# Optimization experiments

Hardware: AMD Instinct MI355X
Metric: run time of the kernel (lower is better)

## Reference

```python
"""Hybrid bidirectional encoder trunk: DEPTH layers of parallel head groups (Hymba-style).

Each layer computes x + W_out( concat[DiffAttn(h), NeighAttn2D(h)] * silu(gate) ), where h = RMSNorm(x).
One combined input projection produces the q/k/v columns of both head groups plus a SiLU gate of
the full mixing width. A final RMSNorm is applied after the stack.

Inputs:
  x        (BATCH, SEQ, D_MODEL)
  norm_g   (DEPTH, D_MODEL)            pre-norm gains
  w_in     (DEPTH, D_MODEL, IN_WIDTH)  combined input projection
  w_out    (DEPTH, D_MIX, D_MODEL)     combined output projection
  lam_q1, lam_k1, lam_q2, lam_k2 (DEPTH, DA_HEAD_DIM)  differential-attention lambda vectors
  subln_g  (DEPTH, 2*DA_HEAD_DIM)      per-head RMSNorm gain of differential attention
  rpb      (DEPTH, NA_HEADS, 2*NA_ROWS_MAX-1, 2*NA_COLS-1)  2-D relative position bias
  final_g  (D_MODEL,)
Output: (BATCH, SEQ, D_MODEL)
"""
import math
import jax, jax.numpy as jnp
from jax import lax
import numpy as np

D_MODEL = 1024
BATCH = 8
SEQ = 2048
DEPTH = 4

GRID_W = 64
D_MIX = D_MODEL
DA_HEAD_DIM = 64
DA_WIDTH = D_MIX // 2
DA_HEADS = DA_WIDTH // (2 * DA_HEAD_DIM)
NA_HEAD_DIM = 64
NA_WIDTH = D_MIX - DA_WIDTH
NA_HEADS = NA_WIDTH // NA_HEAD_DIM
NA_ROWS_MAX = 8
NA_COLS = 16
NA_COL_BLOCK = 16
NA_KEY_COLS = NA_COL_BLOCK + NA_COLS
Q_BLOCK = 128
RMS_EPS = 1e-6
SPLITS = (DA_WIDTH, DA_WIDTH, DA_WIDTH, NA_WIDTH, NA_WIDTH, NA_WIDTH, D_MIX)
IN_WIDTH = sum(SPLITS)


def rms_norm(x, g):
    xf = x.astype(jnp.float32)
    y = xf * lax.rsqrt(jnp.mean(xf * xf, axis=-1, keepdims=True) + RMS_EPS)
    return (y * g.astype(jnp.float32)).astype(x.dtype)


def alibi_slopes(n_heads):
    return jnp.asarray(2.0 ** (-8.0 * np.arange(1, n_heads + 1) / n_heads), dtype=jnp.float32)


def diff_attention(q, k, v, lam, lam_init, subln_g):
    B, S, H, _, dh = q.shape
    nb = S // Q_BLOCK
    qb = q.reshape(B, nb, Q_BLOCK, H, 2, dh).transpose(1, 0, 2, 3, 4, 5)
    slopes = alibi_slopes(H)
    kpos = jnp.arange(S)
    scale = dh ** -0.5

    def block(args):
        qi, i = args
        s = jnp.einsum('bqhcd,bkhcd->bhcqk', qi, k,
                       preferred_element_type=jnp.float32) * scale
        qpos = i * Q_BLOCK + jnp.arange(Q_BLOCK)
        dist = jnp.abs(qpos[:, None] - kpos[None, :]).astype(jnp.float32)
        s = s - slopes[None, :, None, None, None] * dist[None, None, None]
        p = jax.nn.softmax(s, axis=-1)
        a = p[:, :, 0] - lam * p[:, :, 1]
        return jnp.einsum('bhqk,bkhe->bqhe', a.astype(v.dtype), v)

    o = lax.map(block, (qb, jnp.arange(nb)))
    o = o.transpose(1, 0, 2, 3, 4).reshape(B, S, H, 2 * dh)
    o = rms_norm(o, subln_g) * (1.0 - lam_init)
    return o.reshape(B, S, H * 2 * dh)


def neighbourhood_attention(q, k, v, rpb):
    B, S, H, d = q.shape
    rows = S // GRID_W
    kr = min(NA_ROWS_MAX, rows)
    qg = q.reshape(B, rows, GRID_W, H, d)
    kg = k.reshape(B, rows, GRID_W, H, d)
    vg = v.reshape(B, rows, GRID_W, H, d)
    nbk = GRID_W // NA_COL_BLOCK
    qcol = np.arange(GRID_W).reshape(nbk, NA_COL_BLOCK)
    qcstart = np.clip(qcol - NA_COLS // 2, 0, GRID_W - NA_COLS)
    kcstart = np.clip(qcol[:, 0] - NA_COLS // 2, 0, GRID_W - NA_KEY_COLS)
    kcol = kcstart[:, None] + np.arange(NA_KEY_COLS)
    col_valid = ((kcol[:, None, :] >= qcstart[:, :, None]) &
                 (kcol[:, None, :] < qcstart[:, :, None] + NA_COLS))
    dc_idx = np.clip(kcol[:, None, :] - qcol[:, :, None],
                     -(NA_COLS - 1), NA_COLS - 1) + NA_COLS - 1
    col_bias = rpb[:, :, dc_idx]
    scale = d ** -0.5

    def row(r):
        rs = jnp.clip(r - kr // 2, 0, rows - kr)
        krows = lax.dynamic_slice_in_dim(kg, rs, kr, axis=1)
        vrows = lax.dynamic_slice_in_dim(vg, rs, kr, axis=1)
        kb = krows[:, :, kcol]
        vb = vrows[:, :, kcol]
        qr = lax.dynamic_index_in_dim(qg, r, axis=1, keepdims=False)
        qr = qr.reshape(B, nbk, NA_COL_BLOCK, H, d)
        s = jnp.einsum('bnqhd,brnkhd->bhnqrk', qr, kb,
                       preferred_element_type=jnp.float32) * scale
        dr_idx = rs + jnp.arange(kr) - r + NA_ROWS_MAX - 1
        bias = jnp.take(col_bias, dr_idx, axis=1).transpose(0, 2, 3, 1, 4)
        s = s + bias[None].astype(jnp.float32)
        s = jnp.where(col_valid[None, None, :, :, None, :], s, -jnp.inf)
        shp = s.shape
        p = jax.nn.softmax(s.reshape(B, H, nbk, NA_COL_BLOCK, kr * NA_KEY_COLS), axis=-1).reshape(shp)
        o = jnp.einsum('bhnqrk,brnkhd->bnqhd', p.astype(v.dtype), vb)
        return o.reshape(B, GRID_W, H * d)

    out = lax.map(row, jnp.arange(rows))
    return out.transpose(1, 0, 2, 3).reshape(B, S, H * d)


def hybrid_layer(x, g, w_in, w_out, lq1, lk1, lq2, lk2, subln_g, rpb, lam_init):
    B, S, _ = x.shape
    h = rms_norm(x, g)
    z = jnp.einsum('bsd,de->bse', h, w_in)
    cuts = [int(c) for c in np.cumsum(SPLITS)[:-1]]
    qd, kd, vd, qn, kn, vn, gate = jnp.split(z, cuts, axis=-1)
    qd = qd.reshape(B, S, DA_HEADS, 2, DA_HEAD_DIM)
    kd = kd.reshape(B, S, DA_HEADS, 2, DA_HEAD_DIM)
    vd = vd.reshape(B, S, DA_HEADS, 2 * DA_HEAD_DIM)
    f32 = jnp.float32
    lam = (jnp.exp(jnp.sum(lq1.astype(f32) * lk1.astype(f32)))
           - jnp.exp(jnp.sum(lq2.astype(f32) * lk2.astype(f32))) + lam_init)
    o_da = diff_attention(qd, kd, vd, lam, lam_init, subln_g)
    qn = qn.reshape(B, S, NA_HEADS, NA_HEAD_DIM)
    kn = kn.reshape(B, S, NA_HEADS, NA_HEAD_DIM)
    vn = vn.reshape(B, S, NA_HEADS, NA_HEAD_DIM)
    o_na = neighbourhood_attention(qn, kn, vn, rpb)
    o = jnp.concatenate([o_da, o_na], axis=-1) * jax.nn.silu(gate)
    return x + jnp.einsum('bse,ed->bsd', o, w_out)


def setup_inputs(seed: int = 0) -> dict:
    key = jax.random.key(seed)
    ks = jax.random.split(key, 12)
    f32 = jnp.float32
    x = jax.random.normal(ks[0], (BATCH, SEQ, D_MODEL), f32)
    norm_g = 1.0 + 0.02 * jax.random.normal(ks[1], (DEPTH, D_MODEL), f32)
    w_in = jax.random.normal(ks[2], (DEPTH, D_MODEL, IN_WIDTH), f32) * D_MODEL ** -0.5
    w_out = jax.random.normal(ks[3], (DEPTH, D_MIX, D_MODEL), f32) * D_MIX ** -0.5
    lam_q1 = 0.1 * jax.random.normal(ks[4], (DEPTH, DA_HEAD_DIM), f32)
    lam_k1 = 0.1 * jax.random.normal(ks[5], (DEPTH, DA_HEAD_DIM), f32)
    lam_q2 = 0.1 * jax.random.normal(ks[6], (DEPTH, DA_HEAD_DIM), f32)
    lam_k2 = 0.1 * jax.random.normal(ks[7], (DEPTH, DA_HEAD_DIM), f32)
    subln_g = 1.0 + 0.02 * jax.random.normal(ks[8], (DEPTH, 2 * DA_HEAD_DIM), f32)
    rpb = 0.02 * jax.random.normal(ks[9], (DEPTH, NA_HEADS, 2 * NA_ROWS_MAX - 1, 2 * NA_COLS - 1), f32)
    final_g = 1.0 + 0.02 * jax.random.normal(ks[10], (D_MODEL,), f32)
    return {"x": x, "norm_g": norm_g, "w_in": w_in, "w_out": w_out,
            "lam_q1": lam_q1, "lam_k1": lam_k1, "lam_q2": lam_q2, "lam_k2": lam_k2,
            "subln_g": subln_g, "rpb": rpb, "final_g": final_g}


def reference(x, norm_g, w_in, w_out, lam_q1, lam_k1, lam_q2, lam_k2, subln_g, rpb, final_g):
    for l in range(DEPTH):
        lam_init = 0.8 - 0.6 * math.exp(-0.3 * l)
        x = hybrid_layer(x, norm_g[l], w_in[l], w_out[l], lam_q1[l], lam_k1[l],
                         lam_q2[l], lam_k2[l], subln_g[l], rpb[l], lam_init)
    return rms_norm(x, final_g)
```

## Files before the change

kernel.hip:

```cpp
#include <hip/hip_runtime.h>
#include <hip/hip_cooperative_groups.h>
#include <cstdio>
#include <cstdint>
namespace cg = cooperative_groups;

typedef unsigned short bf16_t;
typedef short bf16x8 __attribute__((ext_vector_type(8)));
typedef float f32x4 __attribute__((ext_vector_type(4)));
typedef float f32x16 __attribute__((ext_vector_type(16)));
typedef unsigned u32x4 __attribute__((ext_vector_type(4)));
typedef unsigned u32x2 __attribute__((ext_vector_type(2)));

constexpr int D_MODEL = 1024, BATCH = 8, SEQ = 2048, DEPTH = 4, NTOK = BATCH * SEQ;
constexpr int IN_W = 4096;
constexpr size_t ZS_QD = 0, ZS_KD = (size_t)NTOK * 512, ZS_QN = (size_t)NTOK * 1024, ZS_KN = (size_t)NTOK * 1536, ZS_GATE = (size_t)NTOK * 2048;
constexpr size_t VS_VD = 0, VS_VN = (size_t)NTOK * 512;
constexpr int ZP = 3072;
constexpr float RMS_EPS = 1e-6f;
constexpr float LOG2E = 1.4426950408889634f;
constexpr int NTHREADS = 512;
#ifndef REP_GEMM0
#define REP_GEMM0 1
#endif
#ifndef REP_DA
// ... 302 lines not shown
        for (int a = 0; a < 2; ++a)
#pragma unroll
            for (int b = 0; b < 2; ++b)
#pragma unroll
                for (int m = 0; m < 4; ++m)
#pragma unroll
                    for (int n = 0; n < 2; ++n) acc[a][b][m][n] = (f32x4){0.f, 0.f, 0.f, 0.f};
        cur = nxt; cA = nA; cB = nB; ++ui;
        if constexpr (ALIGN_EPI) { if (wr == 1) PG8_BAR; }
    }
    PG8_WAIT_V(0);
    if constexpr (!ALIGN_EPI) { if (wr == 0) PG8_BAR; }
    PG8_BAR;
    if constexpr (Epi::AFTER_DRAIN) { E.fused(acc, cur, wr, wc, fr, fq, lds, wid, lane); S.done(cur); }
#undef PG8_SA
#undef PG8_SB
#undef PG8_STAGE
#undef PG8_LDA
#undef PG8_LDB
#undef PG8_MMA
#undef PG8_WAIT_V
#undef PG8_WAIT_L
#undef PG8_BAR
#undef PG8_SCHED
}
}


namespace pg8 {
struct EpiZ {
    static constexpr bool PERM = true, AFTER_DRAIN = false;
    bf16_t* z; bf16_t* vT; const float* rss;
    __device__ __forceinline__ void operator()(const f32x4 (&acc)[2][2][4][2], const Unit& u, int wr, int wc, int fr, int fq) const {
        f32x4 part[2][4];
#pragma unroll
        for (int ai = 0; ai < 2; ++ai)
#pragma unroll
            for (int m = 0; m < 4; ++m) part[ai][m] = *(const f32x4*)(rss + (size_t)(u.pm * BM + ai * HALF + wr * 64 + m * 16 + fr) * 16 + 4 * fq);
        float rstdv[2][4];
#pragma unroll
        for (int ai = 0; ai < 2; ++ai)
#pragma unroll
            for (int m = 0; m < 4; ++m) {
                float s = (part[ai][m][0] + part[ai][m][1]) + (part[ai][m][2] + part[ai][m][3]);
                s += __shfl_xor(s, 16); s += __shfl_xor(s, 32);
                rstdv[ai][m] = rsqrtf(s * (1.0f / 1024.0f) + RMS_EPS);
            }
#pragma unroll
        for (int ai = 0; ai < 2; ++ai)
#pragma unroll
            for (int m = 0; m < 4; ++m) {
                const int row = u.pm * BM + ai * HALF + wr * 64 + m * 16 + fr;
                const float rstd = rstdv[ai][m];
                const int b = row >> 11, s = row & 2047;
#pragma unroll
                for (int bj = 0; bj < 2; ++bj) {
                    const int tn = 2 * u.pn + bj;
                    const int cw = 32 * wc + 8 * fq;
                    const f32x4 v0 = acc[ai][bj][m][0] * rstd, v1 = acc[ai][bj][m][1] * rstd;
                    u32x4 w; w.x = ::cvt_pk_bf16(v0[0], v0[1]); w.y = ::cvt_pk_bf16(v0[2], v0[3]); w.z = ::cvt_pk_bf16(v1[0], v1[1]); w.w = ::cvt_pk_bf16(v1[2], v1[3]);
                    if (tn < 24) {
                        bf16_t* dst;
                        if (tn < 8) dst = z + (size_t)(tn >> 2) * ZS_KD + ((size_t)((b * 4 + (tn & 3)) * 2048 + s)) * 128 + cw;
                        else if (tn < 16) dst = z + ZS_QN + (size_t)((tn - 8) >> 2) * (ZS_KN - ZS_QN) + ((size_t)((b * 8 + ((tn - 8) & 3) * 2 + (cw >> 6)) * 2048 + s)) * 64 + (cw & 63);
                        else dst = z + ZS_GATE + (size_t)row * 1024 + (tn - 16) * 128 + cw;
                        *(u32x4*)dst = w;
                    } else {
                        const unsigned ox = __shfl_xor(w.x, 1), oy = __shfl_xor(w.y, 1), oz = __shfl_xor(w.z, 1), ow = __shfl_xor(w.w, 1);
                        const bool odd = fr & 1;
                        const unsigned a0 = odd ? oz : w.x, a1 = odd ? ow : w.y;
                        const unsigned b0 = odd ? w.z : ox, b1 = odd ? w.w : oy;
                        const unsigned p0 = (a0 & 0xffffu) | (b0 << 16), p1 = (a0 >> 16) | (b0 & 0xffff0000u);
                        const unsigned p2 = (a1 & 0xffffu) | (b1 << 16), p3 = (a1 >> 16) | (b1 & 0xffff0000u);
                        const int ch0 = cw + (odd ? 4 : 0), se = s & ~1;
                        bf16_t* dst;
                        if (tn < 28) dst = vT + VS_VD + ((size_t)(((b * 4 + (tn - 24)) * 32 + (se >> 6)) * 128 + ch0)) * 64 + (se & 63);
                        else dst = vT + VS_VN + ((size_t)(((b * 8 + (tn - 28) * 2 + (ch0 >> 6)) * 32 + (se >> 6)) * 64 + (ch0 & 63))) * 64 + (se & 63);
                        *(unsigned*)(dst) = p0; *(unsigned*)(dst + 64) = p1; *(unsigned*)(dst + 128) = p2; *(unsigned*)(dst + 192) = p3;
                    }
                }
            }
    }
};
template <bool WRITE_XB> struct EpiRes {
    static constexpr bool PERM = true, AFTER_DRAIN = false;
    const float* xin; float* xf; bf16_t* xb; float* rss;
    __device__ __forceinline__ void operator()(const f32x4 (&acc)[2][2][4][2], const Unit& u, int wr, int wc, int fr, int fq) const {
#pragma unroll
        for (int ai = 0; ai < 2; ++ai) {
            f32x4 res[4][2][2];
#pragma unroll
            for (int m = 0; m < 4; ++m)
#pragma unroll
                for (int bj = 0; bj < 2; ++bj) {
                    const size_t off = (size_t)(u.pm * BM + ai * HALF + wr * 64 + m * 16 + fr) * 1024 + u.pn * BM + bj * HALF + 32 * wc + 8 * fq;
                    res[m][bj][0] = *(const f32x4*)(xin + off); res[m][bj][1] = *(const f32x4*)(xin + off + 4);
                }
            __builtin_amdgcn_sched_barrier(0);
#pragma unroll
            for (int m = 0; m < 4; ++m) {
                const int row = u.pm * BM + ai * HALF + wr * 64 + m * 16 + fr;
                float ss = 0.f;
#pragma unroll
                for (int bj = 0; bj < 2; ++bj) {
                    const size_t off = (size_t)row * 1024 + u.pn * BM + bj * HALF + 32 * wc + 8 * fq;
                    const f32x4 v0 = res[m][bj][0] + acc[ai][bj][m][0], v1 = res[m][bj][1] + acc[ai][bj][m][1];
                    *(f32x4*)(xf + off) = v0; *(f32x4*)(xf + off + 4) = v1;
                    if (WRITE_XB) { u32x4 w; w.x = ::cvt_pk_bf16(v0[0], v0[1]); w.y = ::cvt_pk_bf16(v0[2], v0[3]); w.z = ::cvt_pk_bf16(v1[0], v1[1]); w.w = ::cvt_pk_bf16(v1[2], v1[3]); *(u32x4*)(xb + off) = w; }
                    ss += (v0[0] * v0[0] + v0[1] * v0[1]) + (v0[2] * v0[2] + v0[3] * v0[3]) + (v1[0] * v1[0] + v1[1] * v1[1]) + (v1[2] * v1[2] + v1[3] * v1[3]);
                }
                ss += __shfl_xor(ss, 16); ss += __shfl_xor(ss, 32);
                if (fq == 0) rss[(size_t)row * 16 + u.pn * 4 + wc] = ss;
            }
            __builtin_amdgcn_sched_barrier(0);
        }
    }
};
struct EpiFinal {
    static constexpr bool PERM = true, AFTER_DRAIN = true;
    const float* xin; float* out; const float* fg; float* rss; unsigned* cnt;
    __device__ __forceinline__ void fused(f32x4 (&acc)[2][2][4][2], const Unit& u, int wr, int wc, int fr, int fq, PG8_LAS unsigned char* lds, int wid, int lane) const {
        float ssv[2][4];
#pragma unroll
        for (int ai = 0; ai < 2; ++ai) {
            f32x4 res[4][2][2];
#pragma unroll
            for (int m = 0; m < 4; ++m)
#pragma unroll
                for (int bj = 0; bj < 2; ++bj) {
                    const size_t off = (size_t)(u.pm * BM + ai * HALF + wr * 64 + m * 16 + fr) * 1024 + u.pn * BM + bj * HALF + 32 * wc + 8 * fq;
                    res[m][bj][0] = *(const f32x4*)(xin + off); res[m][bj][1] = *(const f32x4*)(xin + off + 4);
                }
#pragma unroll
            for (int m = 0; m < 4; ++m) {
                float ss = 0.f;
#pragma unroll
                for (int bj = 0; bj < 2; ++bj) {
                    const f32x4 v0 = res[m][bj][0] + acc[ai][bj][m][0], v1 = res[m][bj][1] + acc[ai][bj][m][1];
                    acc[ai][bj][m][0] = v0; acc[ai][bj][m][1] = v1;
                    ss += (v0[0] * v0[0] + v0[1] * v0[1]) + (v0[2] * v0[2] + v0[3] * v0[3]) + (v1[0] * v1[0] + v1[1] * v1[1]) + (v1[2] * v1[2] + v1[3] * v1[3]);
                }
                ss += __shfl_xor(ss, 16); ss += __shfl_xor(ss, 32);
                ssv[ai][m] = ss;
            }
        }
        if (fq == 0) {
#pragma unroll
            for (int ai = 0; ai < 2; ++ai)
#pragma unroll
                for (int m = 0; m < 4; ++m)
                    __hip_atomic_store((unsigned*)rss + (size_t)(u.pm * BM + ai * HALF + wr * 64 + m * 16 + fr) * 16 + u.pn * 4 + wc, __float_as_uint(ssv[ai][m]), __ATOMIC_RELAXED, __HIP_MEMORY_SCOPE_AGENT);
        }
        asm volatile("s_waitcnt vmcnt(0)" ::: "memory");
        if (lane == 0) __hip_atomic_fetch_add(cnt + 64 * u.pm, 1u, __ATOMIC_RELAXED, __HIP_MEMORY_SCOPE_AGENT);
        if (wid == 0) {
            unsigned spins = 0;
            while ((unsigned)__builtin_amdgcn_readfirstlane(__hip_atomic_load(cnt + 64 * u.pm, __ATOMIC_RELAXED, __HIP_MEMORY_SCOPE_AGENT)) < 32u) {
                __builtin_amdgcn_s_sleep(2);
                if (++spins > (1u << 22)) break;
            }
            __builtin_amdgcn_fence(__ATOMIC_ACQUIRE, "agent");
        }
        asm volatile("s_waitcnt vmcnt(0) lgkmcnt(0)" ::: "memory"); __builtin_amdgcn_s_barrier(); asm volatile("" ::: "memory");
        float rstdv[2][4];
#pragma unroll
        for (int ai = 0; ai < 2; ++ai)
#pragma unroll
            for (int m = 0; m < 4; ++m) {
                const unsigned* rp = (const unsigned*)rss + (size_t)(u.pm * BM + ai * HALF + wr * 64 + m * 16 + fr) * 16 + 4 * fq;
                float s = 0.f;
#pragma unroll
                for (int k = 0; k < 4; ++k) s += __uint_as_float(__hip_atomic_load(rp + k, __ATOMIC_RELAXED, __HIP_MEMORY_SCOPE_AGENT));
                s += __shfl_xor(s, 16); s += __shfl_xor(s, 32);
                rstdv[ai][m] = rsqrtf(s * (1.0f / 1024.0f) + RMS_EPS);
            }
        f32x4 gv[2][2];
#pragma unroll
        for (int bj = 0; bj < 2; ++bj) { const int c0 = u.pn * BM + bj * HALF + 32 * wc + 8 * fq; gv[bj][0] = *(const f32x4*)(fg + c0); gv[bj][1] = *(const f32x4*)(fg + c0 + 4); }
#pragma unroll
        for (int ai = 0; ai < 2; ++ai)
#pragma unroll
            for (int m = 0; m < 4; ++m)
#pragma unroll
                for (int bj = 0; bj < 2; ++bj) {
                    const size_t off = (size_t)(u.pm * BM + ai * HALF + wr * 64 + m * 16 + fr) * 1024 + u.pn * BM + bj * HALF + 32 * wc + 8 * fq;
                    *(f32x4*)(out + off) = acc[ai][bj][m][0] * rstdv[ai][m] * gv[bj][0];
                    *(f32x4*)(out + off + 4) = acc[ai][bj][m][1] * rstdv[ai][m] * gv[bj][1];
                }
    }
};
}
constexpr int LDS_PHASE_BYTES = 143360;
constexpr int LDS_RPB_OFF = LDS_PHASE_BYTES + 16 + 128, LDS_RPB_BYTES = 8 * 465 * 4 + 128;

constexpr int DA_KP = 272, DA_VP = 144;
constexpr int DA_KBYTES = 128 * DA_KP, DA_VSUB = 128 * DA_VP, DA_VBYTES = 2 * DA_VSUB, DA_STAGE = DA_KBYTES + DA_VBYTES;

__device__ __forceinline__ float silu_f(float x) { return x / (1.0f + __expf(-x)); }

__device__ void da_unit(char* lds, const Params& p, int layer, int unit) {
    int tid_ = threadIdx.x; asm volatile("" : "+v"(tid_)); const int tid = tid_, lane = tid & 63, wid = __builtin_amdgcn_readfirstlane(tid >> 6), r = lane & 31, h2 = lane >> 5;
    const int c = wid & 1, qg = wid >> 1;
    const int g8 = unit >> 3, bh = (unit & 7) * 4 + (g8 >> 4), qb = g8 & 15, b = bh >> 2, h = bh & 3;
    const float slope2 = exp2f(-2.0f * (float)(h + 1)) * LOG2E;
    const float qscale = 0.125f * LOG2E;
    float lam;
    {
        const float v1 = p.lq1[layer * 64 + lane] * p.lk1[layer * 64 + lane], v2 = p.lq2[layer * 64 + lane] * p.lk2[layer * 64 + lane];
        float s1 = v1, s2 = v2;
#pragma unroll
        for (int s = 32; s >= 1; s >>= 1) { s1 += __shfl_xor(s1, s); s2 += __shfl_xor(s2, s); }
        lam = __expf(s1) - __expf(s2) + p.lam_init[layer];
    }
    const int q0 = qb * 128 + qg * 32;
    const size_t tokq = (size_t)b * SEQ + q0 + r;
    bf16x8 qf[4];
#pragma unroll
    for (int t = 0; t < 4; ++t) {
        const u32x4 w = *(const u32x4*)(p.z + ZS_QD + ((size_t)(bh * 2048 + q0 + r)) * 128 + c * 64 + t * 16 + h2 * 8);
        u32x4 o;
        o.x = cvt_pk_bf16(bflo(w.x) * qscale, bfhi(w.x) * qscale); o.y = cvt_pk_bf16(bflo(w.y) * qscale, bfhi(w.y) * qscale);
        o.z = cvt_pk_bf16(bflo(w.z) * qscale, bfhi(w.z) * qscale); o.w = cvt_pk_bf16(bflo(w.w) * qscale, bfhi(w.w) * qscale);
        qf[t] = __builtin_bit_cast(bf16x8, o);
    }
    f32x16 O[4], Bs;
#pragma unroll
    for (int k = 0; k < 4; ++k)
#pragma unroll
        for (int e = 0; e < 16; ++e) O[k][e] = 0.f;
#pragma unroll
    for (int e = 0; e < 16; ++e) Bs[e] = -slope2 * (float)(16 * (e >> 3) + (e & 7));
    float mrow = -1e30f, lrow = 0.f;
    const float qrel = (float)(8 * h2) - (float)(q0 + r);
    const bf16_t* Kg = p.z + ZS_KD + ((size_t)bh * 2048) * 128 + tid * 8;
    const bf16_t* Vg = p.vT + VS_VD + ((size_t)bh * 32) * 8192 + tid * 8;
    const int kr_ = tid >> 4, kc_ = tid & 15, vr_ = tid >> 3, vc_ = tid & 7;
    constexpr int NT = SEQ / 128;
    auto tile_of = [&](int i) { return (i < NT - qb) ? (qb + i) : (NT - 1 - i); };
    u32x4 rk[4], rv[4];
    {
        const int t0 = tile_of(0);
#pragma unroll
        for (int j = 0; j < 4; ++j) { rk[j] = *(const u32x4*)(Kg + (size_t)t0 * 16384 + j * 4096); rv[j] = *(const u32x4*)(Vg + (size_t)t0 * 16384 + j * 4096); }
    }
    __syncthreads();
#pragma unroll
    for (int j = 0; j < 4; ++j) {
        *(u32x4*)(lds + (kr_ + 32 * j) * DA_KP + kc_ * 16) = rk[j];
        *(u32x4*)(lds + DA_KBYTES + (j >> 1) * DA_VSUB + (vr_ + 64 * (j & 1)) * DA_VP + vc_ * 16) = rv[j];
    }
    __syncthreads();
    const int pr = (r & 0x13) | ((r & 4) << 1) | ((r & 8) >> 1);
    if (wid >= 4) __builtin_amdgcn_s_setprio(1);
    {
        const int it = 0; const int kt = qb;
        const char* cK = lds + (it & 1) * DA_STAGE;
        const char* cV = cK + DA_KBYTES;
        char* nK = lds + ((it + 1) & 1) * DA_STAGE;
        if (it + 1 < NT) {
            const int tn = tile_of(it + 1);
#pragma unroll
            for (int j = 0; j < 4; ++j) { rk[j] = *(const u32x4*)(Kg + (size_t)tn * 16384 + j * 4096); rv[j] = *(const u32x4*)(Vg + (size_t)tn * 16384 + j * 4096); }
        }
#pragma unroll
        for (int kb = 0; kb < 4; ++kb) {
            const int k0 = kt * 128 + kb * 32;
            f32x16 s; const float A = 0.f;
            const float kq = (float)k0 + qrel;
#pragma unroll
            for (int e = 0; e < 16; ++e) s[e] = 0.f;
#pragma unroll
            for (int t = 0; t < 4; ++t) {
                const bf16x8 kf = *(const bf16x8*)(cK + (kb * 32 + pr) * DA_KP + c * 128 + t * 32 + h2 * 16);
                s = __builtin_amdgcn_mfma_f32_32x32x16_bf16(kf, qf[t], s, 0, 0, 0);
            }
#pragma unroll
// ... 231 lines not shown
        if (it + 1 < NT) {
            const int tn = tile_of(it + 1);
#pragma unroll
            for (int j = 0; j < 4; ++j) { rk[j] = *(const u32x4*)(Kg + (size_t)tn * 16384 + j * 4096); rv[j] = *(const u32x4*)(Vg + (size_t)tn * 16384 + j * 4096); }
        }
#pragma unroll
        for (int kb = 0; kb < 4; ++kb) {
            const int k0 = kt * 128 + kb * 32;
            f32x16 s; const float A = 0.f;
            const float kq = (float)k0 + qrel;
#pragma unroll
            for (int e = 0; e < 16; ++e) s[e] = 0.f;
#pragma unroll
            for (int t = 0; t < 4; ++t) {
                const bf16x8 kf = *(const bf16x8*)(cK + (kb * 32 + pr) * DA_KP + c * 128 + t * 32 + h2 * 16);
                s = __builtin_amdgcn_mfma_f32_32x32x16_bf16(kf, qf[t], s, 0, 0, 0);
            }
#pragma unroll
            for (int e = 0; e < 16; ++e) s[e] = fmaf(fabsf(kq + (float)(16 * (e >> 3) + (e & 7))), -slope2, s[e]);
            float mx = s[0];
#pragma unroll
            for (int e = 1; e < 16; ++e) mx = fmaxf(mx, s[e]);
            mx += A;
            mx = fmaxf(mx, __shfl_xor(mx, 32));
            if (!__all(mx <= mrow + 8.0f)) {
                const float mnew = fmaxf(mrow, mx);
                const float alpha = fast_exp2(mrow - mnew);
#pragma unroll
                for (int k = 0; k < 4; ++k) O[k] = O[k] * alpha;
                lrow *= alpha; mrow = mnew;
            }
            const float mm = mrow - A;
            float ps = 0.f;
#pragma unroll
            for (int e = 0; e < 16; ++e) { s[e] = fast_exp2(s[e] - mm); ps += s[e]; }
            lrow += ps;
            bf16x8 pb[2];
#pragma unroll
            for (int sp = 0; sp < 2; ++sp) {
                u32x4 w;
                w.x = cvt_pk_bf16(s[8 * sp + 0], s[8 * sp + 1]); w.y = cvt_pk_bf16(s[8 * sp + 2], s[8 * sp + 3]);
                w.z = cvt_pk_bf16(s[8 * sp + 4], s[8 * sp + 5]); w.w = cvt_pk_bf16(s[8 * sp + 6], s[8 * sp + 7]);
                pb[sp] = __builtin_bit_cast(bf16x8, w);
            }
#pragma unroll
            for (int sp = 0; sp < 2; ++sp)
#pragma unroll
                for (int k = 0; k < 4; ++k) {
                    const bf16x8 vf = *(const bf16x8*)(cV + (kb >> 1) * DA_VSUB + (32 * k + r) * DA_VP + (32 * (kb & 1) + 16 * sp + 8 * h2) * 2);
                    O[k] = __builtin_amdgcn_mfma_f32_32x32x16_bf16(vf, pb[sp], O[k], 0, 0, 0);
                }
        }

        if (it + 1 < NT) {
#pragma unroll
            for (int j = 0; j < 4; ++j) {
                *(u32x4*)(nK + (kr_ + 32 * j) * DA_KP + kc_ * 16) = rk[j];
                *(u32x4*)(nK + DA_KBYTES + (j >> 1) * DA_VSUB + (vr_ + 64 * (j & 1)) * DA_VP + vc_ * 16) = rv[j];
            }
        }
        __syncthreads();
    }
        }
    }
    const float lsum = lrow + __shfl_xor(lrow, 32);
    float* xch = (float*)lds + qg * 4096;
    if (c == 1) {
        const float i1 = lam / lsum;
#pragma unroll
        for (int k = 0; k < 4; ++k)
#pragma unroll
            for (int e = 0; e < 16; ++e) xch[(k * 16 + e) * 64 + lane] = O[k][e] * i1;
    }
    __syncthreads();
    if (c == 0) {
        const float i0 = 1.0f / lsum;
        float ss = 0.f;
#pragma unroll
        for (int k = 0; k < 4; ++k)
#pragma unroll
            for (int e = 0; e < 16; ++e) { const float a = O[k][e] * i0 - xch[(k * 16 + e) * 64 + lane]; O[k][e] = a; ss += a * a; }
        ss += __shfl_xor(ss, 32);
        const float rstd = rsqrtf(ss * (1.0f / 128.0f) + RMS_EPS) * (1.0f - p.lam_init[layer]);
        const float* sg = p.subln_g + layer * 128;
        u32x2 gwv[16]; f32x4 ggv[16];
#pragma unroll
        for (int k = 0; k < 4; ++k)
#pragma unroll
            for (int g = 0; g < 4; ++g) {
                const int d0 = 32 * k + 8 * g + 4 * h2;
                ggv[k * 4 + g] = *(const f32x4*)(sg + d0);
                gwv[k * 4 + g] = *(const u32x2*)(p.z + ZS_GATE + tokq * 1024 + h * 128 + d0);
            }
        __builtin_amdgcn_sched_barrier(0);
#pragma unroll
        for (int k = 0; k < 4; ++k)
#pragma unroll
            for (int g = 0; g < 4; ++g) {
                const int d0 = 32 * k + 8 * g + 4 * h2;
                const f32x4 gg = ggv[k * 4 + g];
                const u32x2 gw = gwv[k * 4 + g];
                const float o0 = O[k][4 * g + 0] * rstd * gg[0] * silu_f(bflo(gw.x));
                const float o1 = O[k][4 * g + 1] * rstd * gg[1] * silu_f(bfhi(gw.x));
                const float o2 = O[k][4 * g + 2] * rstd * gg[2] * silu_f(bflo(gw.y));
                const float o3 = O[k][4 * g + 3] * rstd * gg[3] * silu_f(bfhi(gw.y));
                u32x2 w; w.x = cvt_pk_bf16(o0, o1); w.y = cvt_pk_bf16(o2, o3);
                *(u32x2*)(p.o + tokq * 1024 + h * 128 + d0) = w;
            }
    }
}

__device__ void na_unit(char* lds, const Params& p, int layer, int unit) {
    int tid_ = threadIdx.x; asm volatile("" : "+v"(tid_)); const int tid = tid_, lane = tid & 63, wid = __builtin_amdgcn_readfirstlane(tid >> 6), fr = lane & 15, fq = lane >> 4;
    const int hp = unit & 3, rr0 = (unit >> 2) & 31, b = unit >> 7;
    const int h = 2 * hp + (wid >> 2), n = wid & 3;
    const float* rph = (const float*)(lds + LDS_RPB_OFF) + h * 465;
    const int r = rr0;
    const int rs = min(max(r - 4, 0), 24);
    const int kcstart = min(max(16 * n - 8, 0), 32);
    const int qcol = 16 * n + fr;
    const int qcstart = min(max(qcol - 8, 0), 48);
    const size_t tokq = (size_t)b * SEQ + r * 64 + qcol;
    bf16x8 qf[2];
#pragma unroll
    for (int t = 0; t < 2; ++t) qf[t] = *(const bf16x8*)(p.z + ZS_QN + ((size_t)((b * 8 + h) * 2048 + r * 64 + qcol)) * 64 + t * 32 + fq * 8);
    bf16x8 kfr[8][4];
    {
        const int kc = kcstart + 8 * (fr >> 2) + (fr & 3);
        const bf16_t* kg0 = p.z + ZS_KN + ((size_t)((b * 8 + h) * 2048 + rs * 64 + kc)) * 64 + fq * 8;
#pragma unroll
        for (int rr = 0; rr < 8; ++rr)
#pragma unroll
            for (int T = 0; T < 2; ++T) {
                const bf16_t* kg = kg0 + (size_t)(rr * 64 + 4 * T) * 64;
                kfr[rr][2 * T] = *(const bf16x8*)(kg); kfr[rr][2 * T + 1] = *(const bf16x8*)(kg + 32);
            }
    }
    __builtin_amdgcn_sched_barrier(0);
    const float c1 = 0.125f * LOG2E;
    float sc[8][8];
    float mx = -1e30f;
#pragma unroll
    for (int rr = 0; rr < 8; ++rr) {
#pragma unroll
        for (int T = 0; T < 2; ++T) {
            f32x4 s = (f32x4){0.f, 0.f, 0.f, 0.f};
            s = __builtin_amdgcn_mfma_f32_16x16x32_bf16(kfr[rr][2 * T], qf[0], s, 0, 0, 0);
            s = __builtin_amdgcn_mfma_f32_16x16x32_bf16(kfr[rr][2 * T + 1], qf[1], s, 0, 0, 0);
            const int dr = rs + rr - r + 7;
#pragma unroll
            for (int e = 0; e < 4; ++e) {
                const int kcol = kcstart + 8 * fq + e + 4 * T;
                const bool valid = (kcol >= qcstart) && (kcol < qcstart + 16);
                const int dc = min(max(kcol - qcol, -15), 15) + 15;
                const float bias = rph[dr * 31 + dc];
                const float v = valid ? fmaf(s[e], c1, bias) : -1e30f;
                sc[rr][4 * T + e] = v;
                mx = fmaxf(mx, v);
            }
        }
    }
    __builtin_amdgcn_sched_barrier(0);
    bf16x8 vfr[4][8];
    {
        const bf16_t* vg0 = p.vT + VS_VN + ((size_t)(((b * 8 + h) * 32 + rs) * 64 + fr)) * 64 + kcstart + 8 * fq;
#pragma unroll
        for (int dt = 0; dt < 4; ++dt)
#pragma unroll
            for (int rr = 0; rr < 8; ++rr) vfr[dt][rr] = *(const bf16x8*)(vg0 + (size_t)(rr * 64 + 16 * dt) * 64);
    }
    mx = fmaxf(mx, __shfl_xor(mx, 16)); mx = fmaxf(mx, __shfl_xor(mx, 32));
    float l = 0.f;
    bf16x8 pb[8];
#pragma unroll
    for (int rr = 0; rr < 8; ++rr) {
#pragma unroll
        for (int e = 0; e < 8; ++e) { sc[rr][e] = fast_exp2(sc[rr][e] - mx); l += sc[rr][e]; }
        u32x4 w;
        w.x = cvt_pk_bf16(sc[rr][0], sc[rr][1]); w.y = cvt_pk_bf16(sc[rr][2], sc[rr][3]);
        w.z = cvt_pk_bf16(sc[rr][4], sc[rr][5]); w.w = cvt_pk_bf16(sc[rr][6], sc[rr][7]);
        pb[rr] = __builtin_bit_cast(bf16x8, w);
    }
    l += __shfl_xor(l, 16); l += __shfl_xor(l, 32);
// ... 241 lines not shown
                                const int kcol = kcstart + 8 * fq + e + 4 * T;
                                const bool valid = (kcol >= qcstart) && (kcol < qcstart + 16);
                                v[n][4 * T + e] = valid ? fmaf(s[e], c1, v[n][4 * T + e]) : -1e30f;
                            }
                        }
                    }
                }
#pragma unroll
                for (int n = 0; n < 4; ++n) {
                    const int kcstart = n == 0 ? 0 : (n == 1 ? 8 : (n == 2 ? 24 : 32));
                    float ps = 0.f;
#pragma unroll
                    for (int e = 0; e < 8; ++e) { v[n][e] = fast_exp2(v[n][e]); ps += v[n][e]; }
                    lrow[n] += ps;
                    u32x4 w;
                    w.x = cvt_pk_bf16(v[n][0], v[n][1]); w.y = cvt_pk_bf16(v[n][2], v[n][3]); w.z = cvt_pk_bf16(v[n][4], v[n][5]); w.w = cvt_pk_bf16(v[n][6], v[n][7]);
                    const bf16x8 pb = __builtin_bit_cast(bf16x8, w);
#pragma unroll
                    for (int dt = 0; dt < 4; ++dt) {
                        const bf16x8 vf = *(const bf16x8*)(cV + dt * 16 * NA_P + kcstart * 2);
                        O[n][dt] = __builtin_amdgcn_mfma_f32_16x16x32_bf16(vf, pb, O[n][dt], 0, 0, 0);
                    }
                }
            }
        }
        if (st + 1 < nsteps) {
            *(u32x4*)(nxt + lw) = rk[0]; *(u32x4*)(nxt + lw + 64 * NA_P) = rk[1];
            *(u32x4*)(nxt + NA_KBYTES + lw) = rv[0]; *(u32x4*)(nxt + NA_KBYTES + lw + 64 * NA_P) = rv[1];
        }
        __syncthreads();
    }
    int bad = 0;
#pragma unroll
    for (int n = 0; n < 4; ++n) { lrow[n] += __shfl_xor(lrow[n], 16); lrow[n] += __shfl_xor(lrow[n], 32); bad |= !(lrow[n] < 1e30f); }
    {
        volatile unsigned* bflag = (volatile unsigned*)(lds + LDS_PHASE_BYTES + 8);
        if (tid == 0) *bflag = 0u;
        __syncthreads();
        if (__any(bad) && lane == 0) *bflag = 1u;
        __syncthreads();
        if (*bflag != 0u) { if (tid == 0) *(volatile unsigned*)(lds + LDS_PHASE_BYTES + 12) = 1u; return; }
    }
    u32x2 gwv[4][4];
#pragma unroll
    for (int n = 0; n < 4; ++n)
#pragma unroll
        for (int dt = 0; dt < 4; ++dt) gwv[n][dt] = *(const u32x2*)(p.z + ZS_GATE + ((size_t)b * SEQ + rq * 64 + 16 * n + fr) * 1024 + 512 + h * 64 + 16 * dt + 4 * fq);
    __builtin_amdgcn_sched_barrier(0);
#pragma unroll
    for (int n = 0; n < 4; ++n) {
        const float l = lrow[n];
        const float il = 1.0f / l;
        const size_t tokq = (size_t)b * SEQ + rq * 64 + 16 * n + fr;
#pragma unroll
        for (int dt = 0; dt < 4; ++dt) {
            const int d0 = 16 * dt + 4 * fq;
            const u32x2 gw = gwv[n][dt];
            const float o0 = O[n][dt][0] * il * silu_f(bflo(gw.x)), o1 = O[n][dt][1] * il * silu_f(bfhi(gw.x));
            const float o2 = O[n][dt][2] * il * silu_f(bflo(gw.y)), o3 = O[n][dt][3] * il * silu_f(bfhi(gw.y));
            u32x2 w; w.x = cvt_pk_bf16(o0, o1); w.y = cvt_pk_bf16(o2, o3);
            *(u32x2*)(p.o + tokq * 1024 + 512 + h * 64 + d0) = w;
        }
    }
}

__global__ void __launch_bounds__(NTHREADS) fwd_megakernel(Params p) {
    extern __shared__ __attribute__((aligned(16))) char lds[];
    if (p.never) cg::this_grid().sync();
    volatile LAS unsigned* st = (volatile LAS unsigned*)(lds + LDS_PHASE_BYTES);
    if (threadIdx.x < 4) st[threadIdx.x] = 0u;
    __syncthreads();
    const XcdBarrier gb = xcd_barrier_post(p.bar, st);
    prologue_phase(lds, p);
    xcd_barrier(gb);
    for (int layer = 0; layer < DEPTH; ++layer) {
        for (int rep = 0; rep < REP_GEMM0; ++rep) {
        { pg8::Gemm g{p.xb, p.wi_t + (size_t)layer * 4096 * 1024, NTOK, IN_W, 1024}; pg8::StaticOrder S; S.init(NTOK, IN_W, (int)gridDim.x, (int)blockIdx.x);
          pg8::EpiZ E{p.z, p.vT, p.rss};
          pg8::gemm_phase<pg8::EpiZ, pg8::StaticOrder, true, true>((PG8_LAS unsigned char*)lds, g, S, E); }
        xcd_barrier(gb);
        }
        { int t0_ = threadIdx.x; asm volatile("" : "+v"(t0_));
          for (int i = t0_; i < 8 * 465; i += NTHREADS) ((float*)(lds + LDS_RPB_OFF))[i] = p.rpb[(size_t)layer * 8 * 465 + i] * LOG2E;
          if (t0_ == 0) *(volatile unsigned*)(lds + LDS_PHASE_BYTES + 12) = 0u; }
        __syncthreads();
        for (int rep = 0; rep < REP_ATT; ++rep) {
        for (int u = blockIdx.x; u < 512 + 256; u += gridDim.x) {
            if (u < 512) { if (rep < REP_DA) da_unit(lds, p, layer, u); } else { if (rep < REP_NA) na_super(lds, p, layer, u - 512); }
        }
        __syncthreads();
        if (*(volatile unsigned*)(lds + LDS_PHASE_BYTES + 12) != 0u) {
            for (int u = blockIdx.x; u < 512 + 256; u += gridDim.x) if (u >= 512) na_super_online(lds, p, layer, u - 512);
        }
        xcd_barrier(gb);
        }
        { pg8::Gemm g{p.o, p.wo_t + (size_t)layer * 1024 * 1024, NTOK, 1024, 1024}; pg8::StaticOrder S; S.init(NTOK, 1024, (int)gridDim.x, (int)blockIdx.x);
          if (layer + 1 < DEPTH) { pg8::EpiRes<true> E{layer == 0 ? p.x : p.xf, p.xf, p.xb, p.rss};
            pg8::gemm_phase<pg8::EpiRes<true>, pg8::StaticOrder, true, true>((PG8_LAS unsigned char*)lds, g, S, E); }
          else if (gridDim.x == 256) { pg8::EpiFinal E{p.xf, p.xf, p.final_g, p.rss, p.bar + XCD_BAR_WORDS};
            pg8::gemm_phase<pg8::EpiFinal, pg8::StaticOrder, false, true>((PG8_LAS unsigned char*)lds, g, S, E); return; }
          else { pg8::EpiRes<false> E{p.xf, p.xf, p.xb, p.rss};
            pg8::gemm_phase<pg8::EpiRes<false>, pg8::StaticOrder, true, true>((PG8_LAS unsigned char*)lds, g, S, E); } }
        xcd_barrier(gb);
    }
    final_phase(p);
}

constexpr size_t LDS_BYTES = LDS_RPB_OFF + LDS_RPB_BYTES;

extern "C" void kernel_launch(void* const* d_in, const int* in_sizes, int n_in, void* d_out, int out_size, void* d_ws, size_t ws_size, hipStream_t stream) {
    static int grid_blocks = 0;
    if (!grid_blocks) {
        int dev = 0, cus = 0, per_cu = 0;
        hipGetDevice(&dev);
        hipDeviceGetAttribute(&cus, hipDeviceAttributeMultiprocessorCount, dev);
        hipFuncSetAttribute((const void*)fwd_megakernel, hipFuncAttributeMaxDynamicSharedMemorySize, (int)LDS_BYTES);
        hipOccupancyMaxActiveBlocksPerMultiprocessor(&per_cu, fwd_megakernel, NTHREADS, LDS_BYTES);
        if (per_cu < 1) per_cu = 1;
        if (per_cu > 1) per_cu = 1;
        grid_blocks = cus * per_cu;
    }
    Params p{};
    p.x = (const float*)d_in[0]; p.norm_g = (const float*)d_in[1]; p.w_in = (const float*)d_in[2]; p.w_out = (const float*)d_in[3];
    p.lq1 = (const float*)d_in[4]; p.lk1 = (const float*)d_in[5]; p.lq2 = (const float*)d_in[6]; p.lk2 = (const float*)d_in[7];
    p.subln_g = (const float*)d_in[8]; p.rpb = (const float*)d_in[9]; p.final_g = (const float*)d_in[10];
    p.xf = (float*)d_out;
    char* w = (char*)d_ws; size_t off = 0;
    auto take = [&](size_t bytes) { char* r = w + off; off += (bytes + 255) & ~(size_t)255; return r; };
    p.wi_t = (bf16_t*)take((size_t)DEPTH * 4096 * 1024 * 2);
    p.wo_t = (bf16_t*)take((size_t)DEPTH * 1024 * 1024 * 2);
    p.xb = (bf16_t*)take((size_t)NTOK * 1024 * 2);
    p.rss = (float*)take((size_t)NTOK * 16 * 4);
    p.z = (bf16_t*)take((size_t)NTOK * ZP * 2);
    p.vT = (bf16_t*)take((size_t)BATCH * 1024 * SEQ * 2);
    p.o = (bf16_t*)take((size_t)NTOK * 1024 * 2);
    p.bar = (unsigned*)take((size_t)(XCD_BAR_WORDS + 64 * 64) * 4);
    (void)hipMemsetAsync(p.bar, 0, (size_t)(XCD_BAR_WORDS + 64 * 64) * 4, stream);
    for (int l = 0; l < DEPTH; ++l) p.lam_init[l] = (float)(0.8 - 0.6 * exp(-0.3 * (double)l));
    void* args[] = {&p};
    hipError_t e = hipLaunchCooperativeKernel((const void*)fwd_megakernel, dim3(grid_blocks), dim3(NTHREADS), args, LDS_BYTES, stream);
    if (e != hipSuccess) fprintf(stderr, "cooperative launch failed: %s (grid %d)\n", hipGetErrorString(e), grid_blocks);
}
```

Baseline: 1.465 ms.

## Carry residual stream in bf16 between layers and stage subln gains in LDS

The residual stream between layers is now held only as bf16 (xb) rather than an fp32 copy plus a bf16 copy. Each out-projection epilogue reads the bf16 residual, adds the accumulator, and writes bf16 back; fp32 is used only for the layer-0 input and the final output. This removes an fp32 read and write of the 64 MB residual per layer, at the cost of rounding the residual to bf16 every layer, which may drift from the reference. Separately, the diff-attention subln gain vector is copied into LDS once per layer instead of being loaded from global memory per thread.

```diff
diff --git a/kernel.hip b/kernel.hip
--- a/kernel.hip
+++ b/kernel.hip
@@ -408,19 +408,20 @@
             }
     }
 };
-template <bool WRITE_XB> struct EpiRes {
-    static constexpr bool PERM = true, AFTER_DRAIN = false;
-    const float* xin; float* xf; bf16_t* xb; float* rss;
+template <int XIN, int OUT> struct EpiRes2 {
+    static constexpr bool PERM = true, AFTER_DRAIN = false, TOUCH = false;
+    const float* xin32; const bf16_t* xinb; bf16_t* xb; float* xf; float* rss;
     __device__ __forceinline__ void operator()(const f32x4 (&acc)[2][2][4][2], const Unit& u, int wr, int wc, int fr, int fq) const {
 #pragma unroll
         for (int ai = 0; ai < 2; ++ai) {
-            f32x4 res[4][2][2];
+            f32x4 res[XIN == 0 ? 4 : 1][2][2]; u32x4 rb[XIN == 0 ? 1 : 4][2];
 #pragma unroll
             for (int m = 0; m < 4; ++m)
 #pragma unroll
                 for (int bj = 0; bj < 2; ++bj) {
                     const size_t off = (size_t)(u.pm * BM + ai * HALF + wr * 64 + m * 16 + fr) * 1024 + u.pn * BM + bj * HALF + 32 * wc + 8 * fq;
-                    res[m][bj][0] = *(const f32x4*)(xin + off); res[m][bj][1] = *(const f32x4*)(xin + off + 4);
+                    if (XIN == 0) { res[m][bj][0] = *(const f32x4*)(xin32 + off); res[m][bj][1] = *(const f32x4*)(xin32 + off + 4); }
+                    else rb[m][bj] = *(const u32x4*)(xinb + off);
                 }
             __builtin_amdgcn_sched_barrier(0);
 #pragma unroll
@@ -430,9 +431,12 @@
 #pragma unroll
                 for (int bj = 0; bj < 2; ++bj) {
                     const size_t off = (size_t)row * 1024 + u.pn * BM + bj * HALF + 32 * wc + 8 * fq;
-                    const f32x4 v0 = res[m][bj][0] + acc[ai][bj][m][0], v1 = res[m][bj][1] + acc[ai][bj][m][1];
-                    *(f32x4*)(xf + off) = v0; *(f32x4*)(xf + off + 4) = v1;
-                    if (WRITE_XB) { u32x4 w; w.x = ::cvt_pk_bf16(v0[0], v0[1]); w.y = ::cvt_pk_bf16(v0[2], v0[3]); w.z = ::cvt_pk_bf16(v1[0], v1[1]); w.w = ::cvt_pk_bf16(v1[2], v1[3]); *(u32x4*)(xb + off) = w; }
+                    f32x4 r0, r1;
+                    if (XIN == 0) { r0 = res[m][bj][0]; r1 = res[m][bj][1]; }
+                    else { const u32x4 w = rb[m][bj]; r0 = (f32x4){bflo(w.x), bfhi(w.x), bflo(w.y), bfhi(w.y)}; r1 = (f32x4){bflo(w.z), bfhi(w.z), bflo(w.w), bfhi(w.w)}; }
+                    const f32x4 v0 = r0 + acc[ai][bj][m][0], v1 = r1 + acc[ai][bj][m][1];
+                    if (OUT == 0) { u32x4 w; w.x = ::cvt_pk_bf16(v0[0], v0[1]); w.y = ::cvt_pk_bf16(v0[2], v0[3]); w.z = ::cvt_pk_bf16(v1[0], v1[1]); w.w = ::cvt_pk_bf16(v1[2], v1[3]); *(u32x4*)(xb + off) = w; }
+                    else { *(f32x4*)(xf + off) = v0; *(f32x4*)(xf + off + 4) = v1; }
                     ss += (v0[0] * v0[0] + v0[1] * v0[1]) + (v0[2] * v0[2] + v0[3] * v0[3]) + (v1[0] * v1[0] + v1[1] * v1[1]) + (v1[2] * v1[2] + v1[3] * v1[3]);
                 }
                 ss += __shfl_xor(ss, 16); ss += __shfl_xor(ss, 32);
@@ -444,25 +448,26 @@
 };
 struct EpiFinal {
     static constexpr bool PERM = true, AFTER_DRAIN = true;
-    const float* xin; float* out; const float* fg; float* rss; unsigned* cnt;
+    const bf16_t* xinb; float* out; const float* fg; float* rss; unsigned* cnt;
     __device__ __forceinline__ void fused(f32x4 (&acc)[2][2][4][2], const Unit& u, int wr, int wc, int fr, int fq, PG8_LAS unsigned char* lds, int wid, int lane) const {
         float ssv[2][4];
 #pragma unroll
         for (int ai = 0; ai < 2; ++ai) {
-            f32x4 res[4][2][2];
+            u32x4 rb[4][2];
 #pragma unroll
             for (int m = 0; m < 4; ++m)
 #pragma unroll
                 for (int bj = 0; bj < 2; ++bj) {
                     const size_t off = (size_t)(u.pm * BM + ai * HALF + wr * 64 + m * 16 + fr) * 1024 + u.pn * BM + bj * HALF + 32 * wc + 8 * fq;
-                    res[m][bj][0] = *(const f32x4*)(xin + off); res[m][bj][1] = *(const f32x4*)(xin + off + 4);
+                    rb[m][bj] = *(const u32x4*)(xinb + off);
                 }
 #pragma unroll
             for (int m = 0; m < 4; ++m) {
                 float ss = 0.f;
 #pragma unroll
                 for (int bj = 0; bj < 2; ++bj) {
-                    const f32x4 v0 = res[m][bj][0] + acc[ai][bj][m][0], v1 = res[m][bj][1] + acc[ai][bj][m][1];
+                    const u32x4 w = rb[m][bj];
+                    const f32x4 v0 = (f32x4){bflo(w.x), bfhi(w.x), bflo(w.y), bfhi(w.y)} + acc[ai][bj][m][0], v1 = (f32x4){bflo(w.z), bfhi(w.z), bflo(w.w), bfhi(w.w)} + acc[ai][bj][m][1];
                     acc[ai][bj][m][0] = v0; acc[ai][bj][m][1] = v1;
                     ss += (v0[0] * v0[0] + v0[1] * v0[1]) + (v0[2] * v0[2] + v0[3] * v0[3]) + (v1[0] * v1[0] + v1[1] * v1[1]) + (v1[2] * v1[2] + v1[3] * v1[3]);
                 }
@@ -517,7 +522,7 @@
 };
 }
 constexpr int LDS_PHASE_BYTES = 143360;
-constexpr int LDS_RPB_OFF = LDS_PHASE_BYTES + 16 + 128, LDS_RPB_BYTES = 8 * 465 * 4 + 128;
+constexpr int LDS_RPB_OFF = LDS_PHASE_BYTES + 16 + 128, LDS_SG_OFF = LDS_RPB_OFF + 8 * 465 * 4 + 128, LDS_RPB_BYTES = 8 * 465 * 4 + 128 + 512;
 
 constexpr int DA_KP = 272, DA_VP = 144;
 constexpr int DA_KBYTES = 128 * DA_KP, DA_VSUB = 128 * DA_VP, DA_VBYTES = 2 * DA_VSUB, DA_STAGE = DA_KBYTES + DA_VBYTES;
@@ -915,14 +920,13 @@
             for (int e = 0; e < 16; ++e) { const float a = O[k][e] * i0 - xch[(k * 16 + e) * 64 + lane]; O[k][e] = a; ss += a * a; }
         ss += __shfl_xor(ss, 32);
         const float rstd = rsqrtf(ss * (1.0f / 128.0f) + RMS_EPS) * (1.0f - p.lam_init[layer]);
-        const float* sg = p.subln_g + layer * 128;
-        u32x2 gwv[16]; f32x4 ggv[16];
+        const float* sg = (const float*)(lds + LDS_SG_OFF);
+        u32x2 gwv[16];
 #pragma unroll
         for (int k = 0; k < 4; ++k)
 #pragma unroll
             for (int g = 0; g < 4; ++g) {
                 const int d0 = 32 * k + 8 * g + 4 * h2;
-                ggv[k * 4 + g] = *(const f32x4*)(sg + d0);
                 gwv[k * 4 + g] = *(const u32x2*)(p.z + ZS_GATE + tokq * 1024 + h * 128 + d0);
             }
         __builtin_amdgcn_sched_barrier(0);
@@ -931,7 +935,7 @@
 #pragma unroll
             for (int g = 0; g < 4; ++g) {
                 const int d0 = 32 * k + 8 * g + 4 * h2;
-                const f32x4 gg = ggv[k * 4 + g];
+                const f32x4 gg = *(const f32x4*)(sg + d0);
                 const u32x2 gw = gwv[k * 4 + g];
                 const float o0 = O[k][4 * g + 0] * rstd * gg[0] * silu_f(bflo(gw.x));
                 const float o1 = O[k][4 * g + 1] * rstd * gg[1] * silu_f(bfhi(gw.x));
@@ -1339,6 +1343,7 @@
         }
         { int t0_ = threadIdx.x; asm volatile("" : "+v"(t0_));
           for (int i = t0_; i < 8 * 465; i += NTHREADS) ((float*)(lds + LDS_RPB_OFF))[i] = p.rpb[(size_t)layer * 8 * 465 + i] * LOG2E;
+          if (t0_ < 128) ((float*)(lds + LDS_SG_OFF))[t0_] = p.subln_g[layer * 128 + t0_];
           if (t0_ == 0) *(volatile unsigned*)(lds + LDS_PHASE_BYTES + 12) = 0u; }
         __syncthreads();
         for (int rep = 0; rep < REP_ATT; ++rep) {
@@ -1352,12 +1357,14 @@
         xcd_barrier(gb);
         }
         { pg8::Gemm g{p.o, p.wo_t + (size_t)layer * 1024 * 1024, NTOK, 1024, 1024}; pg8::StaticOrder S; S.init(NTOK, 1024, (int)gridDim.x, (int)blockIdx.x);
-          if (layer + 1 < DEPTH) { pg8::EpiRes<true> E{layer == 0 ? p.x : p.xf, p.xf, p.xb, p.rss};
-            pg8::gemm_phase<pg8::EpiRes<true>, pg8::StaticOrder, true, true>((PG8_LAS unsigned char*)lds, g, S, E); }
-          else if (gridDim.x == 256) { pg8::EpiFinal E{p.xf, p.xf, p.final_g, p.rss, p.bar + XCD_BAR_WORDS};
+          if (layer == 0) { pg8::EpiRes2<0, 0> E{p.x, p.xb, p.xb, p.xf, p.rss};
+            pg8::gemm_phase<pg8::EpiRes2<0, 0>, pg8::StaticOrder, true, true>((PG8_LAS unsigned char*)lds, g, S, E); }
+          else if (layer + 1 < DEPTH) { pg8::EpiRes2<1, 0> E{p.x, p.xb, p.xb, p.xf, p.rss};
+            pg8::gemm_phase<pg8::EpiRes2<1, 0>, pg8::StaticOrder, true, true>((PG8_LAS unsigned char*)lds, g, S, E); }
+          else if (gridDim.x == 256) { pg8::EpiFinal E{p.xb, p.xf, p.final_g, p.rss, p.bar + XCD_BAR_WORDS};
             pg8::gemm_phase<pg8::EpiFinal, pg8::StaticOrder, false, true>((PG8_LAS unsigned char*)lds, g, S, E); return; }
-          else { pg8::EpiRes<false> E{p.xf, p.xf, p.xb, p.rss};
-            pg8::gemm_phase<pg8::EpiRes<false>, pg8::StaticOrder, true, true>((PG8_LAS unsigned char*)lds, g, S, E); } }
+          else { pg8::EpiRes2<1, 1> E{p.x, p.xb, p.xb, p.xf, p.rss};
+            pg8::gemm_phase<pg8::EpiRes2<1, 1>, pg8::StaticOrder, true, true>((PG8_LAS unsigned char*)lds, g, S, E); } }
         xcd_barrier(gb);
     }
     final_phase(p);
```

After: 1.392 ms. 1.05x faster.
